# Performance work log

Hardware: AMD Instinct MI355X
Metric: run time of the kernel (lower is better)

The kernel has to match this reference:

```python
import jax, jax.numpy as jnp
from jax import lax
import numpy as np

D_MODEL = 1024
BATCH = 8
SEQ = 2048
DEPTH = 2

GRID_W = 64
CTX_LEN = 256
BRANCH_WIDTH = 512
N_BRANCH = 3
LRU_WIDTH = BRANCH_WIDTH
LRU_BLOCKS = 8
LRU_BLOCK = LRU_WIDTH // LRU_BLOCKS
LRU_C = 8.0
CONV_W = 4
CONV_LEFT = 2
HG_HEADS = 4
HG_DK = 128
HG_DV = BRANCH_WIDTH // HG_HEADS
HG_QK = HG_HEADS * HG_DK
HG_WIDTH = HG_HEADS * HG_DV
HG_CHUNK = 64
NA_HEADS = 8
NA_DH = BRANCH_WIDTH // NA_HEADS
NA_WIDTH = NA_HEADS * NA_DH
WIN_R = 8
WIN_C = 16
ROPE_BASE = 10000.0
MASK_VALUE = -1e30
D_FF = 4 * D_MODEL
EPS = 1e-6
PROJ_SIZES = (LRU_WIDTH, LRU_WIDTH, HG_QK, 2 * HG_QK, HG_WIDTH, HG_WIDTH, 3 * NA_WIDTH, N_BRANCH * D_MODEL)
D_IN = sum(PROJ_SIZES)


F32 = jnp.float32


def rms_norm(x, g):
    x32 = x.astype(F32)
    y = x32 * lax.rsqrt(jnp.mean(jnp.square(x32), axis=-1, keepdims=True) + EPS)
    return (y * g.astype(F32)).astype(x.dtype)


def modulation(cond, w, b):
    m = (jax.nn.silu(cond) @ w + b)[..., None, :]
    return jnp.split(m, 6, axis=-1)


def split_projection(p):
    idx = np.cumsum(PROJ_SIZES)[:-1].tolist()
    return jnp.split(p, idx, axis=-1)


def centred_depthwise_conv(x, w, b):
    T = x.shape[1]
    xp = jnp.pad(x, ((0, 0), (CONV_LEFT, CONV_W - 1 - CONV_LEFT), (0, 0)))
    out = b
    for j in range(CONV_W):
        out = out + xp[:, j:j + T] * w[j]
    return out


def _lin_combine(left, right):
    a_l, b_l = left
    a_r, b_r = right
    return a_l * a_r, a_r * b_l + b_r


def linear_scan(a, b, h0, reverse):
    a_cum, h = lax.associative_scan(_lin_combine, (a, b), reverse=reverse, axis=1)
    if h0 is not None:
        h = h + a_cum * h0[:, None]
    return h


def rglru_branch(x_in, gate_in, conv_w, conv_b, wa, ba, wx, bx, lam, h0):
    B, T, _ = x_in.shape
    xc = centred_depthwise_conv(x_in, conv_w, conv_b).astype(F32)
    xb = xc.reshape(B, T, LRU_BLOCKS, LRU_BLOCK)
    r = jax.nn.sigmoid(jnp.einsum('btni,dnio->dbtno', xb, wa.astype(F32)).reshape(2, B, T, LRU_WIDTH) + ba.astype(F32)[:, None, None])
    i = jax.nn.sigmoid(jnp.einsum('btni,dnio->dbtno', xb, wx.astype(F32)).reshape(2, B, T, LRU_WIDTH) + bx.astype(F32)[:, None, None])
    log_a = -LRU_C * r * jax.nn.softplus(-lam.astype(F32))[:, None, None]
    a = jnp.exp(log_a)
    b = jnp.sqrt(-jnp.expm1(2.0 * log_a)) * (i * xc[None])
    h0f, h0b = (None, None) if h0 is None else (h0[0], h0[1])
    hf = linear_scan(a[0], b[0], h0f, False)
    hb = linear_scan(a[1], b[1], h0b, True)
    y = ((hf + hb) * jax.nn.gelu(gate_in.astype(F32))).astype(x_in.dtype)
    return y, jnp.stack([hf[:, -1], hb[:, 0]])


def gated_linear_chunks(q, k, v, g, s0):
    B, T, H, _ = q.shape
    n = T // HG_CHUNK

    def chunks(t):
        return t.reshape(B, n, HG_CHUNK, H, t.shape[-1]).transpose(1, 0, 3, 2, 4)

    qc, kc, vc = chunks(q), chunks(k), chunks(v)
    bc = jnp.cumsum(chunks(g), axis=3)
    incl = jnp.tril(jnp.ones((HG_CHUNK, HG_CHUNK), dtype=bool))

    def step(S, inp):
        qi, ki, vi, bi = inp
        diff = bi[:, :, :, None, :] - bi[:, :, None, :, :]
        decay = jnp.where(incl[:, :, None], jnp.exp(jnp.minimum(diff, 0.0)), 0.0)
        att = jnp.einsum('bhtd,bhsd,bhtsd->bhts', qi, ki, decay)
        o = att @ vi + jnp.einsum('bhtd,bhde->bhte', qi * jnp.exp(bi), S)
        b_last = bi[:, :, -1:, :]
        S = jnp.exp(b_last[:, :, 0, :, None]) * S + jnp.einsum('bhsd,bhse->bhde', ki * jnp.exp(b_last - bi), vi)
        return S, o

    s_fin, o = lax.scan(step, s0, (qc, kc, vc, bc))
    return o.transpose(1, 0, 3, 2, 4).reshape(B, T, H, -1), s_fin


def hgrn2_direction(q, f_raw, v, lb, s0, reverse):
    f = lb + (1.0 - lb) * jax.nn.sigmoid(f_raw)
    g = jnp.log(f)
    k = 1.0 - f
    if reverse:
        q, k, v, g = (jnp.flip(t, axis=1) for t in (q, k, v, g))
    o, s = gated_linear_chunks(q, k, v, g, s0)
    if reverse:
        o = jnp.flip(o, axis=1)
    return o, s


def hgrn2_branch(q_raw, f_raw, i_raw, og_raw, lb, norm_g, s0):
    B, T, _ = q_raw.shape
    q = jax.nn.silu(q_raw.astype(F32)).reshape(B, T, HG_HEADS, HG_DK)
    f = f_raw.astype(F32).reshape(B, T, 2, HG_HEADS, HG_DK)
    v = i_raw.astype(F32).reshape(B, T, HG_HEADS, HG_DV)
    lbh = lb.reshape(2, HG_HEADS, HG_DK)
    if s0 is None:
        s0 = jnp.zeros((2, B, HG_HEADS, HG_DK, HG_DV), F32)
    o_f, s_f = hgrn2_direction(q, f[:, :, 0], v, lbh[0], s0[0], False)
    o_b, s_b = hgrn2_direction(q, f[:, :, 1], v, lbh[1], s0[1], True)
    o = rms_norm(o_f + o_b, norm_g) * jax.nn.sigmoid(og_raw.astype(F32).reshape(B, T, HG_HEADS, HG_DV))
    return o.reshape(B, T, HG_WIDTH).astype(q_raw.dtype), jnp.stack([s_f, s_b])


def na_heads(qkv, q_g, k_g):
    B, T, _ = qkv.shape
    qkv = qkv.reshape(B, T, 3, NA_HEADS, NA_DH)
    return rms_norm(qkv[:, :, 0], q_g), rms_norm(qkv[:, :, 1], k_g), qkv[:, :, 2]


def axial_rope(x):
    T, dh = x.shape[1], x.shape[-1]
    half = dh // 2
    nf = half // 2
    t = jnp.arange(T)
    inv_freq = ROPE_BASE ** (-jnp.arange(nf, dtype=F32) / nf)

    def rotate(xh, pos):
        ang = pos.astype(F32)[:, None] * inv_freq
        cos = jnp.cos(ang)[None, :, None, :]
        sin = jnp.sin(ang)[None, :, None, :]
        x1 = xh[..., :nf].astype(F32)
        x2 = xh[..., nf:].astype(F32)
        return jnp.concatenate([x1 * cos - x2 * sin, x2 * cos + x1 * sin], axis=-1)

    out = jnp.concatenate([rotate(x[..., :half], t // GRID_W), rotate(x[..., half:], t % GRID_W)], axis=-1)
    return out.astype(x.dtype)


def neighbourhood_attention(q, k, v, q_plain, k_ctx, v_ctx, rpb):
    B, T, H, dh = q.shape
    rows = T // GRID_W
    wr = min(WIN_R, rows)
    scale = dh ** -0.5
    r = jnp.arange(rows)
    key_rows = jnp.clip(r - wr // 2, 0, rows - wr)[:, None] + jnp.arange(wr)
    col = jnp.arange(GRID_W)
    c_start = jnp.clip(col - WIN_C // 2, 0, GRID_W - WIN_C)
    col_ok = (col[None, :] >= c_start[:, None]) & (col[None, :] < c_start[:, None] + WIN_C)
    d_row = key_rows - r[:, None] + (WIN_R - 1)
    d_col = jnp.clip(col[None, :] - col[:, None], -(WIN_C - 1), WIN_C - 1) + (WIN_C - 1)
    bias = rpb.astype(F32)[:, d_row[:, None, :, None], d_col[None, :, None, :]]

    qg = q.reshape(B, rows, GRID_W, H, dh)
    kg = k.reshape(B, rows, GRID_W, H, dh)[:, key_rows]
    vg = v.reshape(B, rows, GRID_W, H, dh)[:, key_rows]
    s_loc = jnp.einsum('brqhd,brwchd->bhrqwc', qg, kg).astype(F32) * scale + bias[None]
    s_loc = jnp.where(col_ok[:, None, :], s_loc, MASK_VALUE)
    s_ctx = jnp.einsum('brqhd,blhd->bhrql', q_plain.reshape(B, rows, GRID_W, H, dh), k_ctx).astype(F32) * scale
    n_loc = wr * GRID_W
    s = jnp.concatenate([s_loc.reshape(B, H, rows, GRID_W, n_loc), s_ctx], axis=-1)
    p = jax.nn.softmax(s, axis=-1).astype(v.dtype)
    p_loc = p[..., :n_loc].reshape(B, H, rows, GRID_W, wr, GRID_W)
    p_ctx = p[..., n_loc:]
    o = jnp.einsum('bhrqwc,brwchd->brqhd', p_loc, vg) + jnp.einsum('bhrql,blhd->brqhd', p_ctx, v_ctx)
    return o.reshape(B, T, H * dh)


def context_attention(q, k, v):
    B, L, H, dh = q.shape
    s = jnp.einsum('bqhd,bkhd->bhqk', q, k).astype(F32) * dh ** -0.5
    p = jax.nn.softmax(s, axis=-1).astype(v.dtype)
    return jnp.einsum('bhqk,bkhd->bqhd', p, v).reshape(B, L, H * dh)


def merge_branches(ya, yb, yc, gate_raw, w_branch, w_out):
    ys = jnp.stack([ya, yb, yc], axis=-2)
    proj = jnp.einsum('btnw,nwd->btnd', ys, w_branch)
    g = jax.nn.sigmoid(gate_raw.reshape(gate_raw.shape[:-1] + (N_BRANCH, D_MODEL)))
    return jnp.sum(g * proj, axis=-2) @ w_out


def sq_relu_ffn(u, w1, w2):
    return jnp.square(jax.nn.relu(u @ w1)) @ w2


def setup_inputs(seed: int = 0) -> dict:
    key = jax.random.key(seed)
    ks = jax.random.split(key, 26)

    def nrm(k, shape, s):
        return jax.random.normal(k, shape, F32) * s

    a0 = jax.random.uniform(ks[15], (DEPTH, 2, LRU_WIDTH), F32, 0.9, 0.999)
    root = a0 ** (1.0 / LRU_C)
    lru_lambda = jnp.log(root) - jnp.log1p(-root)
    return {
        'x': nrm(ks[0], (BATCH, SEQ, D_MODEL), 1.0),
        'c': nrm(ks[1], (BATCH, D_MODEL), 1.0),
        'ctx': nrm(ks[2], (BATCH, CTX_LEN, D_MODEL), 1.0),
        'c_ctx': nrm(ks[3], (D_MODEL,), 1.0),
        'ada_w': nrm(ks[4], (DEPTH, D_MODEL, 6 * D_MODEL), 0.5 * D_MODEL ** -0.5),
        'ada_b': nrm(ks[5], (DEPTH, 6 * D_MODEL), 0.02),
        'norm1_g': 1.0 + nrm(ks[6], (DEPTH, D_MODEL), 0.02),
        'norm2_g': 1.0 + nrm(ks[7], (DEPTH, D_MODEL), 0.02),
        'w_in': nrm(ks[8], (DEPTH, D_MODEL, D_IN), D_MODEL ** -0.5),
        'conv_w': nrm(ks[9], (DEPTH, CONV_W, LRU_WIDTH), CONV_W ** -0.5),
        'conv_b': nrm(ks[10], (DEPTH, LRU_WIDTH), 0.02),
        'lru_wa': nrm(ks[11], (DEPTH, 2, LRU_BLOCKS, LRU_BLOCK, LRU_BLOCK), LRU_BLOCK ** -0.5),
        'lru_ba': nrm(ks[12], (DEPTH, 2, LRU_WIDTH), 0.02),
        'lru_wx': nrm(ks[13], (DEPTH, 2, LRU_BLOCKS, LRU_BLOCK, LRU_BLOCK), LRU_BLOCK ** -0.5),
        'lru_bx': nrm(ks[14], (DEPTH, 2, LRU_WIDTH), 0.02),
        'lru_lambda': lru_lambda,
        'hg_lb_logits': nrm(ks[16], (2, DEPTH, HG_QK), 0.1),
        'hg_norm_g': 1.0 + nrm(ks[17], (DEPTH, HG_DV), 0.02),
        'na_q_norm_g': 1.0 + nrm(ks[18], (DEPTH, NA_DH), 0.02),
        'na_k_norm_g': 1.0 + nrm(ks[19], (DEPTH, NA_DH), 0.02),
        'na_rpb': nrm(ks[20], (DEPTH, NA_HEADS, 2 * WIN_R - 1, 2 * WIN_C - 1), 0.1),
        'w_branch': nrm(ks[21], (DEPTH, N_BRANCH, BRANCH_WIDTH, D_MODEL), BRANCH_WIDTH ** -0.5),
        'w_out': nrm(ks[22], (DEPTH, D_MODEL, D_MODEL), D_MODEL ** -0.5),
        'ffn_w1': nrm(ks[23], (DEPTH, D_MODEL, D_FF), D_MODEL ** -0.5),
        'ffn_w2': nrm(ks[24], (DEPTH, D_FF, D_MODEL), D_FF ** -0.5),
    }


# ... rest of the reference not shown
```

## Files before the change

kernel.hip:

```cpp
#include <hip/hip_runtime.h>
#include <hip/hip_cooperative_groups.h>
#include <stdint.h>
#include <stdio.h>
namespace cg = cooperative_groups;

#define LAS __attribute__((address_space(3)))
typedef unsigned short bf16_t;
typedef short bf16x8 __attribute__((ext_vector_type(8)));
typedef float f32x4 __attribute__((ext_vector_type(4)));
typedef unsigned u32x4 __attribute__((ext_vector_type(4)));
typedef unsigned u32x2 __attribute__((ext_vector_type(2)));

constexpr int DM = 1024, NB = 8, SEQ = 2048, CTXL = 256, NLAT = NB * SEQ, NCTX = NB * CTXL, NTOK = NLAT + NCTX;
constexpr int PW = 5120, DIN = 8192, DFF = 4096;
constexpr int C_AX = 0, C_AG = 512, C_BQ = 1024, C_BF = 1536, C_BI = 2560, C_BO = 3072, C_CQ = 3584, C_CK = 4096, C_CV = 4608;
constexpr int LDS_BYTES = 163840;
constexpr size_t WS_WIN = 0;
constexpr size_t WS_WB = WS_WIN + (size_t)DIN * DM * 2;
constexpr size_t WS_WO = WS_WB + (size_t)3 * DM * 512 * 2;
constexpr size_t WS_W1 = WS_WO + (size_t)DM * DM * 2;
constexpr size_t WS_W2 = WS_W1 + (size_t)DFF * DM * 2;
constexpr size_t WS_U = WS_W2 + (size_t)DM * DFF * 2;
constexpr size_t WS_P = WS_U + (size_t)NTOK * DM * 2;
constexpr size_t WS_HC = WS_P + (size_t)NTOK * PW * 2;
// ... 1 lines not shown
constexpr size_t WS_AGG = WS_MOD + (size_t)2 * 9 * 6144 * 4;
constexpr size_t WS_ROPE = WS_AGG + (size_t)NB * 36 * 2 * 2 * 512 * 4;
constexpr size_t WS_DUMMY = WS_ROPE + 2048 * 4;
constexpr size_t WS_BAR = WS_DUMMY + (2u << 20);
constexpr size_t WS_END = WS_BAR + 16384;

struct Params {
    const float *x, *c, *ctx, *c_ctx, *ada_w, *ada_b, *norm1_g, *norm2_g, *w_in, *conv_w, *conv_b, *lru_wa, *lru_ba, *lru_wx, *lru_bx, *lru_lambda,
        *hg_lb, *hg_norm_g, *na_qg, *na_kg, *na_rpb, *w_branch, *w_out, *ffn_w1, *ffn_w2;
    float* out; unsigned char* ws;
};


__device__ __forceinline__ unsigned long long ldkarg(int off) { unsigned long long v = 0;
#if defined(__HIP_DEVICE_COMPILE__)
    auto kp = __builtin_amdgcn_kernarg_segment_ptr();
    asm volatile("s_load_dwordx2 %0, %1, %2\n\ts_waitcnt lgkmcnt(0)" : "=s"(v) : "s"(kp), "s"(off));
#endif
    return v; }
template <class T> struct rm_ptr; template <class T> struct rm_ptr<T*> { typedef T type; };
template <class T> __device__ __forceinline__ T* as_global_ptr(unsigned long long v) { return (T*)(__attribute__((address_space(1))) T*)v; }
#define PF(f) (as_global_ptr<rm_ptr<decltype(Params::f)>::type>(ldkarg((int)__builtin_offsetof(Params, f))))

#define GAS __attribute__((address_space(1)))
template <class T> __device__ __forceinline__ GAS T* lnd(T* p) { asm volatile("" : "+v"(p)); return (GAS T*)p; }
__device__ __forceinline__ int tid_() { int t = threadIdx.x; asm volatile("" : "+v"(t)); return t; }
__device__ __forceinline__ float bf2f(unsigned v) { return __uint_as_float(v << 16); }
__device__ __forceinline__ float bflo(unsigned w) { return __uint_as_float(w << 16); }
__device__ __forceinline__ float bfhi(unsigned w) { return __uint_as_float(w & 0xffff0000u); }
__device__ __forceinline__ unsigned f2bf(float f) { unsigned u = __float_as_uint(f); u += 0x7fffu + ((u >> 16) & 1u); return u >> 16; }
typedef __bf16 bf16x2_t __attribute__((ext_vector_type(2)));
typedef float f32x2_t __attribute__((ext_vector_type(2)));
__device__ __forceinline__ unsigned pack2(float lo, float hi) { f32x2_t v = {lo, hi}; bf16x2_t b = __builtin_convertvector(v, bf16x2_t); union { bf16x2_t b; unsigned u; } t; t.b = b; return t.u; }
__device__ __forceinline__ float sigmoidf_(float x) { return __builtin_amdgcn_rcpf(1.0f + __expf(-x)); }
__device__ __forceinline__ f32x4 mfma16(bf16x8 a, bf16x8 b, f32x4 c) { return __builtin_amdgcn_mfma_f32_16x16x32_bf16(a, b, c, 0, 0, 0); }
__device__ __forceinline__ bf16x8 as_bf16x8(u32x4 v) { union { u32x4 u; bf16x8 b; } t; t.u = v; return t.b; }
__device__ __forceinline__ void unpack8(u32x4 w, float* o) { o[0] = bflo(w.x); o[1] = bfhi(w.x); o[2] = bflo(w.y); o[3] = bfhi(w.y); o[4] = bflo(w.z); o[5] = bfhi(w.z); o[6] = bflo(w.w); o[7] = bfhi(w.w); }
__device__ __forceinline__ u32x4 pack8(const float* v) { u32x4 w; w.x = pack2(v[0], v[1]); w.y = pack2(v[2], v[3]); w.z = pack2(v[4], v[5]); w.w = pack2(v[6], v[7]); return w; }

namespace pg8 {
constexpr int BM = 256, BK = 64, HALF = 128, HTB = HALF * BK * 2, NXCD = 8, WGM = 4;
__device__ __forceinline__ int lds_byte(int r, int c) { const int st = (r >> 4) * 2 + (c >> 5), rr = r & 15, cc = c & 31, ob = rr * 64 + cc * 2; return st * 1024 + (ob ^ (((ob >> 9) & 1) << 5)); }
__device__ __forceinline__ void stage_rc(int b, int& R, int& C) { const int st = b / 1024, sb = b % 1024, swz = sb ^ (((sb >> 9) & 1) << 5); R = (st >> 1) * 16 + swz / 64; C = (st & 1) * 32 + (swz % 64) / 2; }
__device__ __forceinline__ int perm32(int rho) { const int n = rho >> 4, i = rho & 15; return 8 * (i >> 2) + 4 * n + (i & 3); }

struct Unit { int pm, pn, sub, nt; size_t aoff, boff; };
struct Gemm { const bf16_t* A; const bf16_t* Bt; int lda, ldb, K; };
struct Sched {
    int nM, nN, nwg, G, c, lda, ldb, nt;
    __device__ void init(int M, int N, int G_, int c_, int lda_, int ldb_) { nM = M / BM; nN = N / BM; nwg = nM * nN; G = G_; c = c_; lda = lda_; ldb = ldb_; nt = 0; }
    __device__ bool next(int i, Unit& u) const {
        const long L = (long)i * G + c; if (L >= nwg) return false;
        int wgid = (int)L; { const int q = nwg / NXCD, r = nwg % NXCD, xcd = wgid % NXCD, off = wgid / NXCD; wgid = (xcd < r ? xcd * (q + 1) : r * (q + 1) + (xcd - r) * q) + off; }
        const int nig = WGM * nN, gid = wgid / nig, fm = gid * WGM, gsz = (nM - fm) < WGM ? (nM - fm) : WGM;
        u.pm = fm + ((wgid % nig) % gsz); u.pn = (wgid % nig) / gsz; u.sub = 0; u.nt = nt;
        u.aoff = (size_t)u.pm * BM * lda * 2;
        u.boff = (size_t)u.pn * BM * ldb * 2;
        return true;
    }
};

template <int ACT> struct EpiStore {
    static constexpr bool PERM = true;
    bf16_t* O; int ldc;
    __device__ __forceinline__ void operator()(const f32x4 (&acc)[2][2][4][2], const Unit& u, int wr, int wc, int fr, int fq) const {
        const int row0 = u.pm * BM + wr * 64 + fr; int colt = u.pn * BM;
        if (ACT == 1) colt = (colt < 2048) ? (1024 + colt) : (2048 + colt);
// ... 336 lines not shown
            for (int j = 0; j < 4; ++j) o4[j] = (v[i][j] * rstd * gg[j]) * (1.0f + scv[j]) + sh[j];
            u32x2 wv; wv.x = pack2(o4[0], o4[1]); wv.y = pack2(o4[2], o4[3]);
            *(u32x2*)(U + (size_t)row * DM + cidx) = wv; }
    }
}
__device__ __forceinline__ void phase_hg_final(const Params& p, int l, int b, int wgi) {
    const int tid = tid_(); const int w = tid >> 6, lane = tid & 63; bf16_t* P = (bf16_t*)(PF(ws) + WS_P);
    const int hd = lane >> 4, e8 = (lane & 15) * 8; const float* png = PF(hg_norm_g);
    float ng[8];
#pragma unroll
    for (int i = 0; i < 8; ++i) ng[i] = png[l * 128 + e8 + i];
    for (int i0 = wgi * 8 + w; i0 < 2304; i0 += 3 * 64) {
        u32x4 ra[3], rb[3], ro[3]; bf16_t* rp[3];
#pragma unroll
        for (int k = 0; k < 3; ++k) { const int i = i0 + 64 * k; const int ic = i < 2304 ? i : i0; const size_t row = ic < 2048 ? (size_t)b * SEQ + ic : (size_t)NLAT + b * CTXL + (ic - 2048);
            rp[k] = P + row * PW; ra[k] = *(const u32x4*)(rp[k] + C_BF + hd * 128 + e8); rb[k] = *(const u32x4*)(rp[k] + C_BF + 512 + hd * 128 + e8); ro[k] = *(const u32x4*)(rp[k] + C_BO + hd * 128 + e8); }
#pragma unroll
        for (int k = 0; k < 3; ++k) {
            float a[8], bb[8], og[8]; unpack8(ra[k], a); unpack8(rb[k], bb); unpack8(ro[k], og);
            float ss = 0.f;
#pragma unroll
            for (int i = 0; i < 8; ++i) { a[i] += bb[i]; ss += a[i] * a[i]; }
            ss += __shfl_xor(ss, 1); ss += __shfl_xor(ss, 2); ss += __shfl_xor(ss, 4); ss += __shfl_xor(ss, 8);
            const float rstd = rsqrtf(ss * (1.0f / 128.0f) + 1e-6f);
            float y[8];
#pragma unroll
            for (int i = 0; i < 8; ++i) y[i] = a[i] * rstd * ng[i] * sigmoidf_(og[i]);
            if (i0 + 64 * k < 2304) *(u32x4*)(rp[k] + C_BO + hd * 128 + e8) = pack8(y);
        }
    }
}

__device__ __forceinline__ size_t agg_idx(int b, int gch, int dir, int which, int ch) { return ((((size_t)b * 36 + gch) * 2 + dir) * 2 + which) * 512 + ch; }
__device__ __forceinline__ float gelu_tanh(float x) { const float u = 0.7978845608028654f * (x + 0.044715f * x * x * x); const float th = 1.0f - 2.0f * __builtin_amdgcn_rcpf(1.0f + __expf(2.0f * u)); return 0.5f * x * (1.0f + th); }
struct LruPtrs { bf16_t* P; float* AGG; const float *cb, *cw, *ba, *bx, *lam; };
__device__ __forceinline__ LruPtrs lru_ptrs() { LruPtrs q; q.P = (bf16_t*)(PF(ws) + WS_P); q.AGG = (float*)(PF(ws) + WS_AGG); q.cb = PF(conv_b); q.cw = PF(conv_w); q.ba = PF(lru_ba); q.bx = PF(lru_bx); q.lam = PF(lru_lambda); return q; }
__device__ __forceinline__ void lru_tile(const Params& p, int l, LAS unsigned char* lds, int item, int mode, int& staged_nb, const LruPtrs& lp) {
    LAS bf16_t* Wl = (LAS bf16_t*)lds;
    LAS bf16_t* Xb = Wl + 256 * 72;
    LAS float* Xf = (LAS float*)(lds + 46080);
    LAS float* Av = Xf + 4096;
    LAS float* Bv = Av + 8192;
    bf16_t* P = lp.P; float* AGG = lp.AGG;
    const int tid = tid_(), w = tid >> 6, lane = tid & 63, l16 = lane & 15, q4 = lane >> 4;
    const int nb = item & 7, rest = item >> 3, gch = rest % 36, b = rest / 36;
    const bool isctx = gch < 4; const int chunk = isctx ? gch : gch - 4, L = isctx ? CTXL : SEQ;
    const size_t seqrow0 = isctx ? (size_t)NLAT + b * CTXL : (size_t)b * SEQ; const int t0 = chunk * 64;
    if (staged_nb != nb) { const float* pwx = PF(lru_wx); const float* pwa = PF(lru_wa);
        for (int e = tid; e < 4 * 64 * 64; e += 512) { const int mat = e >> 12, i = (e >> 6) & 63, c = e & 63; const int dir = mat >> 1, kind = mat & 1;
            const float* W = kind ? pwx : pwa; const float v = W[((size_t)((l * 2 + dir) * 8 + nb) * 64 + i) * 64 + c];
            const int op = dir * 128 + (c >> 4) * 32 + kind * 16 + (c & 15);
            Wl[op * 72 + i] = (bf16_t)f2bf(v); }
        staged_nb = nb;
    }
    {
        const int t = tid >> 3, c8 = (tid & 7) * 8, ch = nb * 64 + c8, tt = t0 + t;
        float a8[8]; const float* pcb = lp.cb; const float* pcw = lp.cw;
        { const f32x4 b0 = *(const f32x4*)(pcb + l * 512 + ch), b1 = *(const f32x4*)(pcb + l * 512 + ch + 4);
#pragma unroll
          for (int i = 0; i < 4; ++i) { a8[i] = b0[i]; a8[4 + i] = b1[i]; } }
#pragma unroll
        for (int j = 0; j < 4; ++j) { const int ts = tt + j - 2;
            if (ts >= 0 && ts < L) { float xv[8]; unpack8(*(const u32x4*)(P + (seqrow0 + ts) * PW + C_AX + ch), xv);
                const f32x4 w0 = *(const f32x4*)(pcw + (l * 4 + j) * 512 + ch), w1 = *(const f32x4*)(pcw + (l * 4 + j) * 512 + ch + 4);
#pragma unroll
                for (int i = 0; i < 4; ++i) { a8[i] += xv[i] * w0[i]; a8[4 + i] += xv[4 + i] * w1[i]; } } }
#pragma unroll
        for (int i = 0; i < 8; ++i) Xf[t * 64 + c8 + i] = a8[i];
        *(LAS u32x4*)(Xb + t * 72 + c8) = pack8(a8);
    }
    __syncthreads();
    {
        const int dir = w >> 2, c = (w & 3) * 16 + l16, ch = nb * 64 + c;
        f32x4 acc[4][2];
#pragma unroll
        for (int mg = 0; mg < 4; ++mg) { acc[mg][0] = (f32x4){0.f, 0.f, 0.f, 0.f}; acc[mg][1] = (f32x4){0.f, 0.f, 0.f, 0.f}; }
#pragma unroll
        for (int ks = 0; ks < 2; ++ks) {
            const bf16x8 B0 = *(const LAS bf16x8*)(Wl + (w * 32 + l16) * 72 + ks * 32 + q4 * 8), B1 = *(const LAS bf16x8*)(Wl + (w * 32 + 16 + l16) * 72 + ks * 32 + q4 * 8);
#pragma unroll
            for (int mg = 0; mg < 4; ++mg) { const bf16x8 A = *(const LAS bf16x8*)(Xb + (mg * 16 + l16) * 72 + ks * 32 + q4 * 8);
                acc[mg][0] = mfma16(A, B0, acc[mg][0]); acc[mg][1] = mfma16(A, B1, acc[mg][1]); }
        }
        const float ba = lp.ba[(l * 2 + dir) * 512 + ch], bx = lp.bx[(l * 2 + dir) * 512 + ch], lam = lp.lam[(l * 2 + dir) * 512 + ch];
        const float sp = log1pf(expf(-lam));
#pragma unroll
        for (int mg = 0; mg < 4; ++mg)
#pragma unroll
            for (int j = 0; j < 4; ++j) { const int t = mg * 16 + q4 * 4 + j;
                const float ea = 1.0f + __expf(-(acc[mg][0][j] + ba)), ex = 1.0f + __expf(-(acc[mg][1][j] + bx)); const float inv = __builtin_amdgcn_rcpf(ea * ex);
                const float r = inv * ex, ig = inv * ea;
                const float la = -8.0f * r * sp; const float a = __expf(la); const float x2 = 2.0f * la;
                float om = -x2 * (1.0f + x2 * (0.5f + x2 * (0.16666667f + x2 * (0.041666668f + x2 * 0.0083333338f))));
                if (x2 < -0.35f) om = 1.0f - a * a;
                const float bb = sqrtf(fmaxf(om, 0.f)) * ig * Xf[t * 64 + c];
                Av[(dir * 64 + t) * 64 + c] = a; Bv[(dir * 64 + t) * 64 + c] = bb; }
    }
    __syncthreads();
    {
        LAS float* SegA = Xf;
        LAS float* SegB = Xf + 512;
        const int d2 = tid >> 8, seg = (tid >> 6) & 3, c = tid & 63, ch = nb * 64 + c;
        float av[16], bv[16];
#pragma unroll
        for (int k = 0; k < 16; ++k) { const int s = seg * 16 + k; const int t = d2 ? 63 - s : s; const int ix = (d2 * 64 + t) * 64 + c; av[k] = Av[ix]; bv[k] = Bv[ix]; }
        float h = 0.f, ap = 1.f;
#pragma unroll
        for (int k = 0; k < 16; ++k) { h = av[k] * h + bv[k]; ap *= av[k]; }
        SegA[(d2 * 4 + seg) * 64 + c] = ap; SegB[(d2 * 4 + seg) * 64 + c] = h;
        float hin = 0.f;
        if (mode == 1) {
            const int mypos = d2 == 0 ? gch : (gch < 4 ? 3 - gch : 39 - gch);
            for (int p0 = 0; p0 < mypos; p0 += 6) { float Aa[6], Bb[6];
#pragma unroll
                for (int j = 0; j < 6; ++j) { const int pp = p0 + j; const int g = d2 == 0 ? pp : (pp < 4 ? 3 - pp : 39 - pp); const bool ok = pp < mypos;
                    Aa[j] = ok ? AGG[agg_idx(b, ok ? g : 0, d2, 0, ch)] : 1.0f; Bb[j] = ok ? AGG[agg_idx(b, ok ? g : 0, d2, 1, ch)] : 0.0f; }
#pragma unroll
                for (int j = 0; j < 6; ++j) hin = Aa[j] * hin + Bb[j]; }
        }
        __syncthreads();
        if (mode == 0) {
            if (seg == 3) { float A = 1.f, B = 0.f;
#pragma unroll
                for (int s2 = 0; s2 < 4; ++s2) { const float sa = SegA[(d2 * 4 + s2) * 64 + c], sb2 = SegB[(d2 * 4 + s2) * 64 + c]; B = sa * B + sb2; A *= sa; }
                AGG[agg_idx(b, gch, d2, 0, ch)] = A; AGG[agg_idx(b, gch, d2, 1, ch)] = B; }
// ... 105 lines not shown
            vd[0 * 72] = (bf16_t)(a.x & 0xffff); vd[1 * 72] = (bf16_t)(a.x >> 16); vd[2 * 72] = (bf16_t)(a.y & 0xffff); vd[3 * 72] = (bf16_t)(a.y >> 16);
            vd[4 * 72] = (bf16_t)(a.z & 0xffff); vd[5 * 72] = (bf16_t)(a.z >> 16); vd[6 * 72] = (bf16_t)(a.w & 0xffff); vd[7 * 72] = (bf16_t)(a.w >> 16);
            vd[8 * 72] = (bf16_t)(c.x & 0xffff); vd[9 * 72] = (bf16_t)(c.x >> 16); vd[10 * 72] = (bf16_t)(c.y & 0xffff); vd[11 * 72] = (bf16_t)(c.y >> 16);
            vd[12 * 72] = (bf16_t)(c.z & 0xffff); vd[13 * 72] = (bf16_t)(c.z >> 16); vd[14 * 72] = (bf16_t)(c.w & 0xffff); vd[15 * 72] = (bf16_t)(c.w >> 16);
        }
        { const int Tn = T + 1; if (Tn < ntot) { const size_t r0 = (Tn < nloc) ? (size_t)b * SEQ + (krU + Tn) * 64 : (size_t)NLAT + b * CTXL + (Tn - nloc) * 64;
            const bf16_t* kp = P + (r0 + pf_key) * PW + C_CK + pf_h2 * 64 + pf_seg * 16; pk0 = *(const u32x4*)kp; pk1 = *(const u32x4*)(kp + 8);
            const bf16_t* vp = P + (r0 + pf_vkey) * PW + C_CV + pf_h2 * 64 + pf_vseg * 16; pv0 = *(const u32x4*)vp; pv1 = *(const u32x4*)(vp + 8); } }
    };
    auto compute = [&](auto LOC, int T, int buf) {
        constexpr bool loc = decltype(LOC)::value; const int kr = krU + T;
        const LAS bf16_t* KtB = Kt + buf * (4 * 64 * 72); const LAS bf16_t* VtB = KtB + 2 * 64 * 72;
#pragma unroll
        for (int qi = 0; qi < 2; ++qi) {
            if (loc && (kr < kq0[qi] || kr >= kq0[qi] + 8)) continue;
            f32x4 st[4];
#pragma unroll
            for (int g = 0; g < 4; ++g) { const bool use = !loc || (g >= glo && g <= ghi);
                st[g] = (f32x4){0.f, 0.f, 0.f, 0.f};
                if (use) {
#pragma unroll
                    for (int ks = 0; ks < 2; ++ks) st[g] = mfma16(*(const LAS bf16x8*)(KtB + (hh * 64 + g * 16 + l16) * 72 + ks * 32 + q4 * 8), loc ? qrt[qi][ks] : qpl[qi][ks], st[g]);
                    if (loc) { const int dr31 = (kr - rq[qi] + 7) * 31;
#pragma unroll
                        for (int j = 0; j < 4; ++j) { const float sv = st[g][j] + rpbL[hh * 480 + min(max(bbase + g * 16 + j, -15), 15) + 15 + dr31]; st[g][j] = ((mbits >> (g * 4 + j)) & 1u) ? -1e30f : sv; } }
                } else st[g] = (f32x4){-1e30f, -1e30f, -1e30f, -1e30f};
            }
            float tmax = -1e30f;
#pragma unroll
            for (int g = 0; g < 4; ++g)
#pragma unroll
                for (int j = 0; j < 4; ++j) tmax = fmaxf(tmax, st[g][j]);
            tmax = fmaxf(tmax, __shfl_xor(tmax, 16)); tmax = fmaxf(tmax, __shfl_xor(tmax, 32));
            const float mnew = fmaxf(mrun[qi], tmax); const float alpha = __expf(mrun[qi] - mnew); mrun[qi] = mnew;
            float psum = 0.f;
#pragma unroll
            for (int g = 0; g < 4; ++g) { const bool use = !loc || (g >= glo && g <= ghi);
                if (use) {
#pragma unroll
                    for (int j = 0; j < 4; ++j) { const float pv = __expf(st[g][j] - mnew); st[g][j] = pv; psum += pv; }
                } else st[g] = (f32x4){0.f, 0.f, 0.f, 0.f}; }
            lsum[qi] = lsum[qi] * alpha + psum;
#pragma unroll
            for (int i = 0; i < 4; ++i) O[qi][i] *= alpha;
            bf16x8 pb[2];
#pragma unroll
            for (int ks = 0; ks < 2; ++ks) { u32x4 wv; wv.x = pack2(st[2 * ks][0], st[2 * ks][1]); wv.y = pack2(st[2 * ks][2], st[2 * ks][3]); wv.z = pack2(st[2 * ks + 1][0], st[2 * ks + 1][1]); wv.w = pack2(st[2 * ks + 1][2], st[2 * ks + 1][3]); pb[ks] = as_bf16x8(wv); }
#pragma unroll
            for (int ks = 0; ks < 2; ++ks) if (!loc || (2 * ks + 1 >= glo && 2 * ks <= ghi))
#pragma unroll
                for (int dg = 0; dg < 4; ++dg) { const LAS bf16_t* vr = VtB + (hh * 64 + dg * 16 + l16) * 72 + ks * 32 + q4 * 4;
                    const u32x2 lo = *(const LAS u32x2*)vr, hi = *(const LAS u32x2*)(vr + 16); u32x4 av; av.x = lo.x; av.y = lo.y; av.z = hi.x; av.w = hi.y;
                    O[qi][dg] = mfma16(as_bf16x8(av), pb[ks], O[qi][dg]); }
        }
    };
    stage(0, 0);
    __syncthreads();
    for (int T = 0; T < nloc; ++T) {
        stage(T + 1, (T + 1) & 1);
        compute(BoolC<true>{}, T, T & 1);
        __syncthreads();
    }
    for (int T = nloc; T < ntot; ++T) {
        if (T + 1 < ntot) stage(T + 1, (T + 1) & 1);
        compute(BoolC<false>{}, T, T & 1);
        __syncthreads();
    }
#pragma unroll
    for (int qi = 0; qi < 2; ++qi) {
        float ls = lsum[qi]; ls += __shfl_xor(ls, 16); ls += __shfl_xor(ls, 32);
        const float inv = 1.0f / ls;
        bf16_t* op = dry ? ((bf16_t*)(PF(ws) + WS_DUMMY) + (size_t)(blockIdx.x & 63) * 16384 + (size_t)((qi * 8 + w) * 16 + l16) * 64) : (P + (qrow0[qi] + qc) * PW + C_CQ + h * 64);
#pragma unroll
// ... 9 lines not shown
        __builtin_amdgcn_global_load_lds((const unsigned*)(rp + C_BF + dir * 512 + h * 128), (LAS unsigned*)(lds + 135168 + blk * 1024), 16, 0, 0); }
}
__device__ __forceinline__ void hgrn_chain(const Params& p, int l, LAS unsigned char* lds, int chain, int dry = 0) {
    LAS bf16_t* Q0 = (LAS bf16_t*)lds;
    LAS bf16_t* KP = (LAS bf16_t*)(lds + 17408);
    LAS bf16_t* SB = (LAS bf16_t*)(lds + 34816);
    LAS bf16_t* KDT = (LAS bf16_t*)(lds + 69632);
    LAS bf16_t* VT = (LAS bf16_t*)(lds + 88064);
    LAS bf16_t* ATT = (LAS bf16_t*)(lds + 106496);
    LAS float* TOT = (LAS float*)(lds + 115712);
    LAS float* DD = (LAS float*)(lds + 117760);
    const LAS bf16_t* SQ = (const LAS bf16_t*)(lds + 118784);
    const LAS bf16_t* SF = (const LAS bf16_t*)(lds + 135168);
    bf16_t* P = (bf16_t*)(PF(ws) + WS_P);
    const int tid = tid_(), w = __builtin_amdgcn_readfirstlane(tid >> 6), lane = tid & 63, l16 = lane & 15, q4 = lane >> 4;
    const int dir = chain & 1, h = (chain >> 1) & 3, b = chain >> 3;
    const int d = tid & 127, sb = tid >> 7;
    float lbv = 0.f;
    if (l > 0) { const float x0 = PF(hg_lb)[(dir * 2 + 0) * 512 + h * 128 + d], x1 = PF(hg_lb)[(dir * 2 + 1) * 512 + h * 128 + d]; lbv = 1.0f / (1.0f + expf(x0 - x1)); }
    for (int i = tid; i < 64 * 72 / 2; i += 512) ((LAS unsigned*)ATT)[i] = 0u;
    f32x4 S[8];
#pragma unroll
    for (int i = 0; i < 8; ++i) S[i] = (f32x4){0.f, 0.f, 0.f, 0.f};
    { const int gch0 = dir == 0 ? 0 : 3; hgrn_stage(P, lds, w, lane, (size_t)NLAT + b * CTXL + gch0 * 64, dir, h); }
    asm volatile("s_waitcnt vmcnt(0)" ::: "memory");
    __syncthreads();
    for (int ci = 0; ci < 36; ++ci) {
        const int gch = dir == 0 ? ci : (ci < 4 ? 3 - ci : 39 - ci);
        const bool isctx = gch < 4; const int chunk = isctx ? gch : gch - 4;
        const size_t row0 = isctx ? (size_t)NLAT + b * CTXL + chunk * 64 : (size_t)b * SEQ + chunk * 64;
        float bl[16], qv[16], kv[16]; float run = 0.f;
        {
            unsigned vraw[16];
#pragma unroll
            for (int ii = 0; ii < 16; ++ii) { const int t = sb * 16 + ii; vraw[ii] = P[(row0 + (dir ? 63 - t : t)) * PW + C_BI + h * 128 + d]; }
#pragma unroll
            for (int eg = 0; eg < 8; ++eg) { u32x2 wv; wv.x = pack2(S[eg][0], S[eg][1]); wv.y = pack2(S[eg][2], S[eg][3]); *(LAS u32x2*)(SB + (eg * 16 + l16) * 136 + w * 16 + q4 * 4) = wv; }
#pragma unroll
            for (int ii = 0; ii < 16; ++ii) { const int t = sb * 16 + ii;
                const float fr = bf2f(SF[t * 128 + d]), qr = bf2f(SQ[t * 128 + d]);
                const float sg = __builtin_amdgcn_rcpf(1.0f + __expf(-fr)); const float f = lbv + (1.0f - lbv) * sg; run += __logf(f); bl[ii] = run; kv[ii] = 1.0f - f; qv[ii] = qr * __builtin_amdgcn_rcpf(1.0f + __expf(-qr)); }
            TOT[sb * 128 + d] = run;
            u32x4 v0, v1; v0.x = vraw[0] | (vraw[1] << 16); v0.y = vraw[2] | (vraw[3] << 16); v0.z = vraw[4] | (vraw[5] << 16); v0.w = vraw[6] | (vraw[7] << 16);
            v1.x = vraw[8] | (vraw[9] << 16); v1.y = vraw[10] | (vraw[11] << 16); v1.z = vraw[12] | (vraw[13] << 16); v1.w = vraw[14] | (vraw[15] << 16);
            *(LAS u32x4*)(VT + d * 72 + sb * 16) = v0; *(LAS u32x4*)(VT + d * 72 + sb * 16 + 8) = v1;
        }
        __syncthreads();
        if (ci < 35) { const int cn = ci + 1; const int gn = dir == 0 ? cn : (cn < 4 ? 3 - cn : 39 - cn); const bool cx = gn < 4; const int ck = cx ? gn : gn - 4;
            hgrn_stage(P, lds, w, lane, cx ? (size_t)NLAT + b * CTXL + ck * 64 : (size_t)b * SEQ + ck * 64, dir, h); }
        {
            const float t0 = TOT[d], t1 = TOT[128 + d], t2 = TOT[256 + d], t3 = TOT[384 + d];
            const float Bs1 = t0, Bs2 = t0 + t1, Bs3 = Bs2 + t2, total = Bs3 + t3;
            const float Bsb = sb == 0 ? 0.f : (sb == 1 ? Bs1 : (sb == 2 ? Bs2 : Bs3));
            const float eB = __expf(Bsb), eT = __expf(total);
            float kd[16];
#pragma unroll
            for (int ii = 0; ii < 16; ++ii) { const float e0 = __expf(bl[ii]); Q0[(sb * 16 + ii) * 136 + d] = (bf16_t)pack2(qv[ii] * e0 * eB, 0.f);
                const float kp = kv[ii] * __expf(fminf(-(Bsb + bl[ii]), 80.f)); KP[(sb * 16 + ii) * 136 + d] = (bf16_t)pack2(kp, 0.f); kd[ii] = kp * eT; }
            *(LAS u32x4*)(KDT + d * 72 + sb * 16) = pack8(kd); *(LAS u32x4*)(KDT + d * 72 + sb * 16 + 8) = pack8(kd + 8);
            if (sb == 0) DD[d] = eT;
        }
        __syncthreads();
        const bool need_o = !(l == 1 && isctx);
        if (need_o)
#pragma unroll
        for (int k2 = 0; k2 < 2; ++k2) { const int idx = w + 8 * k2;
            if (idx < 10) { const int i = idx < 1 ? 0 : (idx < 3 ? 1 : (idx < 6 ? 2 : 3)); const int j = idx - i * (i + 1) / 2;
                f32x4 sc = (f32x4){0.f, 0.f, 0.f, 0.f};
                const LAS bf16_t* qb = Q0 + (i * 16 + l16) * 136 + q4 * 8; const LAS bf16_t* kb = KP + (j * 16 + l16) * 136 + q4 * 8;
#pragma unroll
                for (int ks = 0; ks < 4; ++ks) sc = mfma16(*(const LAS bf16x8*)(qb + ks * 32), *(const LAS bf16x8*)(kb + ks * 32), sc);
#pragma unroll
                for (int jj = 0; jj < 4; ++jj) { const float v = (i == j && l16 > q4 * 4 + jj) ? 0.f : sc[jj]; ATT[(i * 16 + q4 * 4 + jj) * 72 + j * 16 + l16] = (bf16_t)pack2(v, 0.f); } } }
        __syncthreads();
        if (need_o) {
            bf16x8 SBf[4], VTf[2];
#pragma unroll
            for (int ks = 0; ks < 4; ++ks) SBf[ks] = *(const LAS bf16x8*)(SB + (w * 16 + l16) * 136 + ks * 32 + q4 * 8);
#pragma unroll
            for (int ks = 0; ks < 2; ++ks) VTf[ks] = *(const LAS bf16x8*)(VT + (w * 16 + l16) * 72 + ks * 32 + q4 * 8);
#pragma unroll
            for (int i = 0; i < 4; ++i) { f32x4 oa = (f32x4){0.f, 0.f, 0.f, 0.f};
#pragma unroll
                for (int ks = 0; ks < 4; ++ks) oa = mfma16(SBf[ks], *(const LAS bf16x8*)(Q0 + (i * 16 + l16) * 136 + ks * 32 + q4 * 8), oa);
#pragma unroll
                for (int ks = 0; ks < 2; ++ks) oa = mfma16(VTf[ks], *(const LAS bf16x8*)(ATT + (i * 16 + l16) * 72 + ks * 32 + q4 * 8), oa);
                const int t = i * 16 + l16; u32x2 wv; wv.x = pack2(oa[0], oa[1]); wv.y = pack2(oa[2], oa[3]);
                bf16_t* od = dry ? ((bf16_t*)(PF(ws) + WS_DUMMY) + (size_t)chain * 8192 + t * 128 + w * 16 + q4 * 4) : (P + (row0 + (dir ? 63 - t : t)) * PW + C_BF + dir * 512 + h * 128 + w * 16 + q4 * 4);
                *(u32x2*)od = wv; }
        }
        {
// ... 6 lines not shown
                for (int eg = 0; eg < 8; ++eg) S[eg] = mfma16(A, *(const LAS bf16x8*)(VT + (eg * 16 + l16) * 72 + ks * 32 + q4 * 8), S[eg]); }
        }
        asm volatile("s_waitcnt vmcnt(0)" ::: "memory");
        __syncthreads();
    }
}

__global__ void __launch_bounds__(512, 2) fwd_megakernel(Params p) {
    extern __shared__ __attribute__((aligned(16))) unsigned char lds_raw[];
    LAS unsigned char* lds = (LAS unsigned char*)lds_raw;
    cg::grid_group grid = cg::this_grid();
    volatile LAS unsigned* xst = (volatile LAS unsigned*)(lds + LDS_BYTES - 16);
    if (threadIdx.x == 0) { xst[0] = 0u; xst[1] = 0u; xst[2] = 0u; xst[3] = 0u; }
    __syncthreads();
    const XcdBarrier xbar = xcd_barrier_post((unsigned*)(PF(ws) + WS_BAR), xst);
    const int G = gridDim.x, c = blockIdx.x;

    phase_mod(p, lds); __syncthreads();
    phase_rope(p);
    phase_convert(p, 0, lds);
    if (PF(ws) == nullptr) grid.sync();
    xcd_barrier(xbar);
#define WSP(T, off) ((T*)(PF(ws) + (off)))
    for (int l = 0; l < 2; ++l) {
        const bool lastl = (l == 1);
        const int Mrest = lastl ? NLAT : NTOK;
        if (l > 0) phase_convert(p, l, lds);
        phase_norm(p, l, l == 0 ? PF(x) : PF(out), l == 0 ? PF(ctx) : WSP(const float, WS_HC), PF(norm1_g) + l * DM, 0, NTOK,
                   (l > 0 && G == 256) ? (const float*)(PF(ws) + WS_P + (size_t)NTOK * DFF * 2) : nullptr, WSP(const float, WS_MOD) + (size_t)((l > 0 ? l - 1 : 0) * 9 + 8) * 6144 + 5120);
        xcd_barrier(xbar);

        { pg8::Gemm g{WSP(bf16_t, WS_U), WSP(bf16_t, WS_WIN), DM, DM, DM}; pg8::Sched S; S.init(NTOK, PW, G, c, DM, DM); pg8::EpiStore<0> E{WSP(bf16_t, WS_P), PW}; pg8::gemm_phase(lds, g, S, E); }
        xcd_barrier(xbar);
        if (c < 64) { hgrn_chain(p, l, lds, c);
            sub_barrier((unsigned*)(PF(ws) + WS_BAR) + 3776 + 16 * ((c >> 3) + 8 * l), 8u); phase_hg_final(p, l, c >> 3, c & 7); }
        else { const int cc = c - 64, GG = G - 64; const int nA = lastl ? 512 : 576;
            for (int it = cc; it < nA; it += GG) attn_item(p, l, lds, it);
            int staged = -1; const LruPtrs lp = lru_ptrs();
            for (int it = cc; it < 2304; it += GG) lru_tile(p, l, lds, it, 0, staged, lp);
            sub_barrier((unsigned*)(PF(ws) + WS_BAR) + 3520 + 64 * (2 * l + 1), (unsigned)GG);
            for (int it = cc; it < 2304; it += GG) lru_tile(p, l, lds, it, 1, staged, lp); }
        xcd_barrier(xbar);
        { pg8::Gemm g{WSP(bf16_t, WS_U), WSP(bf16_t, WS_WIN) + (size_t)PW * DM, DM, DM, DM}; pg8::Sched S; S.init(Mrest, 3072, G, c, DM, DM); pg8::EpiStore<1> E{WSP(bf16_t, WS_P), PW}; pg8::gemm_phase(lds, g, S, E); }
        xcd_barrier(xbar);
        { pg8::Gemm g{WSP(bf16_t, WS_P), WSP(bf16_t, WS_WB), PW, 512, 512}; pg8::MergeSched S; S.base.init(Mrest, DM, G, c, PW, 512);
          pg8::EpiMerge E{WSP(bf16_t, WS_P), WSP(bf16_t, WS_U)}; pg8::gemm_phase(lds, g, S, E); }
        xcd_barrier(xbar);
        { pg8::Gemm g{WSP(bf16_t, WS_U), WSP(bf16_t, WS_WO), DM, DM, DM};
          pg8::EpiResid E{l == 0 ? PF(x) : PF(out), l == 0 ? PF(ctx) : WSP(const float, WS_HC), PF(out), WSP(float, WS_HC), WSP(const float, WS_MOD) + (size_t)l * 9 * 6144 + 2048, WSP(float, WS_P)};
          if (!lastl && G == 256) { pg8::SplitSched S; S.base.init(NLAT, DM, G, c, DM, DM); S.sk = 256; pg8::gemm_phase(lds, g, S, E); }
          else { pg8::Sched S; S.init(Mrest, DM, G, c, DM, DM); pg8::gemm_phase(lds, g, S, E); } }
        xcd_barrier(xbar);
        if (!lastl && G == 256) phase_norm(p, l, PF(out), l == 0 ? PF(ctx) : WSP(const float, WS_HC), PF(norm2_g) + l * DM, 3072, Mrest, WSP(const float, WS_P), WSP(const float, WS_MOD) + (size_t)(l * 9 + 8) * 6144 + 2048, WSP(float, WS_HC));
        else phase_norm(p, l, PF(out), WSP(const float, WS_HC), PF(norm2_g) + l * DM, 3072, Mrest);
        xcd_barrier(xbar);
        { pg8::Gemm g{WSP(bf16_t, WS_U), WSP(bf16_t, WS_W1), DM, DM, DM}; pg8::Sched S; S.init(Mrest, DFF, G, c, DM, DM); pg8::EpiStore<2> E{WSP(bf16_t, WS_P), DFF}; pg8::gemm_phase(lds, g, S, E); }
        xcd_barrier(xbar);
        { pg8::Gemm g{WSP(bf16_t, WS_P), WSP(bf16_t, WS_W2), DFF, DFF, DFF};
          float* slab = (float*)(PF(ws) + WS_P + (size_t)NTOK * DFF * 2);
          pg8::EpiResid E{PF(out), WSP(const float, WS_HC), PF(out), WSP(float, WS_HC), WSP(const float, WS_MOD) + (size_t)l * 9 * 6144 + 5120, slab};
          if (!lastl && G == 256) { pg8::SplitSched S; S.base.init(NLAT, DM, G, c, DFF, DFF); S.sk = 1024; pg8::gemm_phase(lds, g, S, E); }
          else { pg8::Sched S; S.init(Mrest, DM, G, c, DFF, DFF); pg8::gemm_phase(lds, g, S, E); } }
        if (!lastl) xcd_barrier(xbar);
    }
}

extern "C" void kernel_launch(void* const* d_in, const int* in_sizes, int n_in, void* d_out, int out_size, void* d_ws, size_t ws_size, hipStream_t stream) {
    static int grid_blocks = 0;
    if (grid_blocks == 0) {
        int dev = 0, cus = 0, per_cu = 0;
        hipGetDevice(&dev);
        hipDeviceGetAttribute(&cus, hipDeviceAttributeMultiprocessorCount, dev);
        hipFuncSetAttribute((const void*)fwd_megakernel, hipFuncAttributeMaxDynamicSharedMemorySize, LDS_BYTES);
        hipOccupancyMaxActiveBlocksPerMultiprocessor(&per_cu, (const void*)fwd_megakernel, 512, LDS_BYTES);
// ... 14 lines not shown
```

Before: 2.366 ms.

## Use raw exp2/log intrinsics, stride V loads, and spread LRU pass two over all blocks

Replaces __expf/__logf with direct exp2/log hardware intrinsics plus scale factors in sigmoid, GeLU, the LRU gates, attention softmax and the HGRN chunk code. The HGRN value loads now walk a pointer by a signed stride instead of recomputing the row index each time. The second LRU pass now runs on all G blocks instead of the G-64 non-HGRN blocks, with the barrier widened to G. This removes idle time on the 64 HGRN blocks, at the cost of making every block wait for the HGRN chain before pass two starts.

New measurement: 2.318 ms. 2.0% less time.

```diff
diff --git a/kernel.hip b/kernel.hip
--- a/kernel.hip
+++ b/kernel.hip
@@ -57,7 +57,9 @@
 typedef __bf16 bf16x2_t __attribute__((ext_vector_type(2)));
 typedef float f32x2_t __attribute__((ext_vector_type(2)));
 __device__ __forceinline__ unsigned pack2(float lo, float hi) { f32x2_t v = {lo, hi}; bf16x2_t b = __builtin_convertvector(v, bf16x2_t); union { bf16x2_t b; unsigned u; } t; t.b = b; return t.u; }
-__device__ __forceinline__ float sigmoidf_(float x) { return __builtin_amdgcn_rcpf(1.0f + __expf(-x)); }
+__device__ __forceinline__ float fexp_(float x) { return __builtin_amdgcn_exp2f(x * 1.4426950408889634f); }
+__device__ __forceinline__ float flog_(float x) { return __builtin_amdgcn_logf(x) * 0.6931471805599453f; }
+__device__ __forceinline__ float sigmoidf_(float x) { return __builtin_amdgcn_rcpf(1.0f + fexp_(-x)); }
 __device__ __forceinline__ f32x4 mfma16(bf16x8 a, bf16x8 b, f32x4 c) { return __builtin_amdgcn_mfma_f32_16x16x32_bf16(a, b, c, 0, 0, 0); }
 __device__ __forceinline__ bf16x8 as_bf16x8(u32x4 v) { union { u32x4 u; bf16x8 b; } t; t.u = v; return t.b; }
 __device__ __forceinline__ void unpack8(u32x4 w, float* o) { o[0] = bflo(w.x); o[1] = bfhi(w.x); o[2] = bflo(w.y); o[3] = bfhi(w.y); o[4] = bflo(w.z); o[5] = bfhi(w.z); o[6] = bflo(w.w); o[7] = bfhi(w.w); }
@@ -460,7 +462,7 @@
 }
 
 __device__ __forceinline__ size_t agg_idx(int b, int gch, int dir, int which, int ch) { return ((((size_t)b * 36 + gch) * 2 + dir) * 2 + which) * 512 + ch; }
-__device__ __forceinline__ float gelu_tanh(float x) { const float u = 0.7978845608028654f * (x + 0.044715f * x * x * x); const float th = 1.0f - 2.0f * __builtin_amdgcn_rcpf(1.0f + __expf(2.0f * u)); return 0.5f * x * (1.0f + th); }
+__device__ __forceinline__ float gelu_tanh(float x) { const float u = 0.7978845608028654f * (x + 0.044715f * x * x * x); const float th = 1.0f - 2.0f * __builtin_amdgcn_rcpf(1.0f + fexp_(2.0f * u)); return 0.5f * x * (1.0f + th); }
 struct LruPtrs { bf16_t* P; float* AGG; const float *cb, *cw, *ba, *bx, *lam; };
 __device__ __forceinline__ LruPtrs lru_ptrs() { LruPtrs q; q.P = (bf16_t*)(PF(ws) + WS_P); q.AGG = (float*)(PF(ws) + WS_AGG); q.cb = PF(conv_b); q.cw = PF(conv_w); q.ba = PF(lru_ba); q.bx = PF(lru_bx); q.lam = PF(lru_lambda); return q; }
 __device__ __forceinline__ void lru_tile(const Params& p, int l, LAS unsigned char* lds, int item, int mode, int& staged_nb, const LruPtrs& lp) {
@@ -516,9 +518,9 @@
         for (int mg = 0; mg < 4; ++mg)
 #pragma unroll
             for (int j = 0; j < 4; ++j) { const int t = mg * 16 + q4 * 4 + j;
-                const float ea = 1.0f + __expf(-(acc[mg][0][j] + ba)), ex = 1.0f + __expf(-(acc[mg][1][j] + bx)); const float inv = __builtin_amdgcn_rcpf(ea * ex);
+                const float ea = 1.0f + fexp_(-(acc[mg][0][j] + ba)), ex = 1.0f + fexp_(-(acc[mg][1][j] + bx)); const float inv = __builtin_amdgcn_rcpf(ea * ex);
                 const float r = inv * ex, ig = inv * ea;
-                const float la = -8.0f * r * sp; const float a = __expf(la); const float x2 = 2.0f * la;
+                const float la = -8.0f * r * sp; const float a = fexp_(la); const float x2 = 2.0f * la;
                 float om = -x2 * (1.0f + x2 * (0.5f + x2 * (0.16666667f + x2 * (0.041666668f + x2 * 0.0083333338f))));
                 if (x2 < -0.35f) om = 1.0f - a * a;
                 const float bb = sqrtf(fmaxf(om, 0.f)) * ig * Xf[t * 64 + c];
@@ -690,13 +692,13 @@
 #pragma unroll
                 for (int j = 0; j < 4; ++j) tmax = fmaxf(tmax, st[g][j]);
             tmax = fmaxf(tmax, __shfl_xor(tmax, 16)); tmax = fmaxf(tmax, __shfl_xor(tmax, 32));
-            const float mnew = fmaxf(mrun[qi], tmax); const float alpha = __expf(mrun[qi] - mnew); mrun[qi] = mnew;
+            const float mnew = fmaxf(mrun[qi], tmax); const float alpha = fexp_(mrun[qi] - mnew); mrun[qi] = mnew;
             float psum = 0.f;
 #pragma unroll
             for (int g = 0; g < 4; ++g) { const bool use = !loc || (g >= glo && g <= ghi);
                 if (use) {
 #pragma unroll
-                    for (int j = 0; j < 4; ++j) { const float pv = __expf(st[g][j] - mnew); st[g][j] = pv; psum += pv; }
+                    for (int j = 0; j < 4; ++j) { const float pv = fexp_(st[g][j] - mnew); st[g][j] = pv; psum += pv; }
                 } else st[g] = (f32x4){0.f, 0.f, 0.f, 0.f}; }
             lsum[qi] = lsum[qi] * alpha + psum;
 #pragma unroll
@@ -772,14 +774,15 @@
         float bl[16], qv[16], kv[16]; float run = 0.f;
         {
             unsigned vraw[16];
-#pragma unroll
-            for (int ii = 0; ii < 16; ++ii) { const int t = sb * 16 + ii; vraw[ii] = P[(row0 + (dir ? 63 - t : t)) * PW + C_BI + h * 128 + d]; }
+            { const bf16_t* vp = P + (row0 + (dir ? 63 - sb * 16 : sb * 16)) * PW + C_BI + h * 128 + d; const long vstep = dir ? -(long)PW : (long)PW;
+#pragma unroll
+              for (int ii = 0; ii < 16; ++ii) { vraw[ii] = *vp; vp += vstep; } }
 #pragma unroll
             for (int eg = 0; eg < 8; ++eg) { u32x2 wv; wv.x = pack2(S[eg][0], S[eg][1]); wv.y = pack2(S[eg][2], S[eg][3]); *(LAS u32x2*)(SB + (eg * 16 + l16) * 136 + w * 16 + q4 * 4) = wv; }
 #pragma unroll
             for (int ii = 0; ii < 16; ++ii) { const int t = sb * 16 + ii;
                 const float fr = bf2f(SF[t * 128 + d]), qr = bf2f(SQ[t * 128 + d]);
-                const float sg = __builtin_amdgcn_rcpf(1.0f + __expf(-fr)); const float f = lbv + (1.0f - lbv) * sg; run += __logf(f); bl[ii] = run; kv[ii] = 1.0f - f; qv[ii] = qr * __builtin_amdgcn_rcpf(1.0f + __expf(-qr)); }
+                const float sg = __builtin_amdgcn_rcpf(1.0f + fexp_(-fr)); const float f = lbv + (1.0f - lbv) * sg; run += flog_(f); bl[ii] = run; kv[ii] = 1.0f - f; qv[ii] = qr * __builtin_amdgcn_rcpf(1.0f + fexp_(-qr)); }
             TOT[sb * 128 + d] = run;
             u32x4 v0, v1; v0.x = vraw[0] | (vraw[1] << 16); v0.y = vraw[2] | (vraw[3] << 16); v0.z = vraw[4] | (vraw[5] << 16); v0.w = vraw[6] | (vraw[7] << 16);
             v1.x = vraw[8] | (vraw[9] << 16); v1.y = vraw[10] | (vraw[11] << 16); v1.z = vraw[12] | (vraw[13] << 16); v1.w = vraw[14] | (vraw[15] << 16);
@@ -792,11 +795,11 @@
             const float t0 = TOT[d], t1 = TOT[128 + d], t2 = TOT[256 + d], t3 = TOT[384 + d];
             const float Bs1 = t0, Bs2 = t0 + t1, Bs3 = Bs2 + t2, total = Bs3 + t3;
             const float Bsb = sb == 0 ? 0.f : (sb == 1 ? Bs1 : (sb == 2 ? Bs2 : Bs3));
-            const float eB = __expf(Bsb), eT = __expf(total);
+            const float eB = fexp_(Bsb), eT = fexp_(total);
             float kd[16];
 #pragma unroll
-            for (int ii = 0; ii < 16; ++ii) { const float e0 = __expf(bl[ii]); Q0[(sb * 16 + ii) * 136 + d] = (bf16_t)pack2(qv[ii] * e0 * eB, 0.f);
-                const float kp = kv[ii] * __expf(fminf(-(Bsb + bl[ii]), 80.f)); KP[(sb * 16 + ii) * 136 + d] = (bf16_t)pack2(kp, 0.f); kd[ii] = kp * eT; }
+            for (int ii = 0; ii < 16; ++ii) { const float e0 = fexp_(bl[ii]); Q0[(sb * 16 + ii) * 136 + d] = (bf16_t)pack2(qv[ii] * e0 * eB, 0.f);
+                const float kp = kv[ii] * fexp_(fminf(-(Bsb + bl[ii]), 80.f)); KP[(sb * 16 + ii) * 136 + d] = (bf16_t)pack2(kp, 0.f); kd[ii] = kp * eT; }
             *(LAS u32x4*)(KDT + d * 72 + sb * 16) = pack8(kd); *(LAS u32x4*)(KDT + d * 72 + sb * 16 + 8) = pack8(kd + 8);
             if (sb == 0) DD[d] = eT;
         }
@@ -869,14 +872,17 @@
 
         { pg8::Gemm g{WSP(bf16_t, WS_U), WSP(bf16_t, WS_WIN), DM, DM, DM}; pg8::Sched S; S.init(NTOK, PW, G, c, DM, DM); pg8::EpiStore<0> E{WSP(bf16_t, WS_P), PW}; pg8::gemm_phase(lds, g, S, E); }
         xcd_barrier(xbar);
-        if (c < 64) { hgrn_chain(p, l, lds, c);
-            sub_barrier((unsigned*)(PF(ws) + WS_BAR) + 3776 + 16 * ((c >> 3) + 8 * l), 8u); phase_hg_final(p, l, c >> 3, c & 7); }
-        else { const int cc = c - 64, GG = G - 64; const int nA = lastl ? 512 : 576;
-            for (int it = cc; it < nA; it += GG) attn_item(p, l, lds, it);
+        {
             int staged = -1; const LruPtrs lp = lru_ptrs();
-            for (int it = cc; it < 2304; it += GG) lru_tile(p, l, lds, it, 0, staged, lp);
-            sub_barrier((unsigned*)(PF(ws) + WS_BAR) + 3520 + 64 * (2 * l + 1), (unsigned)GG);
-            for (int it = cc; it < 2304; it += GG) lru_tile(p, l, lds, it, 1, staged, lp); }
+            if (c < 64) { hgrn_chain(p, l, lds, c);
+                sub_barrier((unsigned*)(PF(ws) + WS_BAR) + 3776 + 16 * ((c >> 3) + 8 * l), 8u); phase_hg_final(p, l, c >> 3, c & 7); }
+            else { const int cc = c - 64, GG = G - 64; const int nA = lastl ? 512 : 576;
+                for (int it = cc; it < nA; it += GG) attn_item(p, l, lds, it);
+                for (int it = cc; it < 2304; it += GG) lru_tile(p, l, lds, it, 0, staged, lp); }
+            sub_barrier((unsigned*)(PF(ws) + WS_BAR) + 3520 + 64 * (2 * l + 1), (unsigned)G);
+            if ((c & 7) != (staged & 7) || staged < 0) staged = -1;
+            for (int it = c; it < 2304; it += G) lru_tile(p, l, lds, it, 1, staged, lp);
+        }
         xcd_barrier(xbar);
         { pg8::Gemm g{WSP(bf16_t, WS_U), WSP(bf16_t, WS_WIN) + (size_t)PW * DM, DM, DM, DM}; pg8::Sched S; S.init(Mrest, 3072, G, c, DM, DM); pg8::EpiStore<1> E{WSP(bf16_t, WS_P), PW}; pg8::gemm_phase(lds, g, S, E); }
         xcd_barrier(xbar);
```
